# Performance work log

Hardware: AMD Instinct MI355X
Metric: run time of the kernel (lower is better)

Reference implementation:

```python
import jax, jax.numpy as jnp
from jax import lax

D_MODEL = 1024
BATCH = 16
SEQ = 256
DEPTH = 2
DEC_BATCH = 8
DEC_SEQ = 2048
PAST_LEN = 256

GRID_W = 64
EPS = 1e-6
MLA_HEADS = 4
Q_LORA = 384
KV_LORA = 256
QK_NOPE = 128
QK_ROPE = 64
V_HEAD = 128
MLA_WIDTH = MLA_HEADS * V_HEAD
ROPE_BASE = 10000.0
Q_BLOCK = 128
LRU_WIDTH = 512
LRU_BLOCKS = 4
LRU_BLOCK = LRU_WIDTH // LRU_BLOCKS
CONV_W = 4
CONV_LEFT = 2
LRU_C = 8.0
IN_COLS = Q_LORA + KV_LORA + QK_ROPE + 2 * LRU_WIDTH
IN_SPLITS = (Q_LORA, Q_LORA + KV_LORA, Q_LORA + KV_LORA + QK_ROPE, Q_LORA + KV_LORA + QK_ROPE + LRU_WIDTH)
POOL_WINDOWS = (2, 4, 8, 16)
POOL_GROUP = D_MODEL // len(POOL_WINDOWS)
PEER_HEADS = 8
N_KEYS = 128
N_EXPERTS = N_KEYS * N_KEYS
PEER_DKEY = 256
PEER_TOPK = 16
PEER_CHUNK = 128


def rmsnorm(x, g):
    xf = x.astype(jnp.float32)
    y = xf * lax.rsqrt(jnp.mean(xf * xf, axis=-1, keepdims=True) + EPS)
    return (y * g.astype(jnp.float32)).astype(x.dtype)


def ada_params(cvec, w_mod, b_mod):
    m = jax.nn.silu(cvec) @ w_mod + b_mod
    return jnp.split(m[:, None, :], 6, axis=-1)


def axial_rope(n_tok):
    n_rows = n_tok // GRID_W
    rows = jnp.repeat(jnp.arange(n_rows, dtype=jnp.float32), GRID_W)
    cols = jnp.tile(jnp.arange(GRID_W, dtype=jnp.float32), n_rows)
    axis_dim = QK_ROPE // 2
    inv_freq = ROPE_BASE ** (-jnp.arange(0, axis_dim, 2, dtype=jnp.float32) / axis_dim)
    ang = jnp.concatenate([rows[:, None] * inv_freq, cols[:, None] * inv_freq], axis=-1)
    return jnp.cos(ang), jnp.sin(ang)


def apply_rope(x, cos, sin):
    xf = x.astype(jnp.float32)
    x1, x2 = xf[..., 0::2], xf[..., 1::2]
    rot = jnp.stack([x1 * cos - x2 * sin, x1 * sin + x2 * cos], axis=-1)
    return rot.reshape(x.shape).astype(x.dtype)


def mla_attention(q_nope, q_rope, k_nope, k_rope, v):
    B, Sq, H, _ = q_nope.shape
    nb = Sq // Q_BLOCK
    scale = (QK_NOPE + QK_ROPE) ** -0.5

    def to_blocks(t):
        return jnp.moveaxis(t.reshape(B, nb, Q_BLOCK, *t.shape[2:]), 1, 0)

    def one_block(qs):
        qn, qr = qs
        s = (jnp.einsum('bqhd,bkhd->bhqk', qn, k_nope).astype(jnp.float32)
             + jnp.einsum('bqhd,bkd->bhqk', qr, k_rope).astype(jnp.float32)) * scale
        p = jax.nn.softmax(s, axis=-1).astype(v.dtype)
        return jnp.einsum('bhqk,bkhd->bqhd', p, v)

    out = lax.map(one_block, (to_blocks(q_nope), to_blocks(q_rope)))
    return jnp.moveaxis(out, 0, 1).reshape(B, Sq, H * V_HEAD)


def depthwise_conv(x, w, b):
    S = x.shape[1]
    xp = jnp.pad(x, ((0, 0), (CONV_LEFT, CONV_W - 1 - CONV_LEFT), (0, 0)))
    y = xp[:, 0:S] * w[0]
    for k in range(1, CONV_W):
        y = y + xp[:, k:k + S] * w[k]
    return y + b


def rglru_coeffs(x, w_r, b_r, w_i, b_i, lam):
    B, S, _ = x.shape
    xf = x.astype(jnp.float32)
    xb = xf.reshape(B, S, LRU_BLOCKS, LRU_BLOCK)
    r = jax.nn.sigmoid(jnp.einsum('bsnc,ncd->bsnd', xb, w_r.astype(jnp.float32)).reshape(B, S, LRU_WIDTH) + b_r)
    i = jax.nn.sigmoid(jnp.einsum('bsnc,ncd->bsnd', xb, w_i.astype(jnp.float32)).reshape(B, S, LRU_WIDTH) + b_i)
    log_a = -LRU_C * r * jax.nn.softplus(-lam.astype(jnp.float32))
    a = jnp.exp(log_a)
    bx = jnp.sqrt(-jnp.expm1(2.0 * log_a)) * (i * xf)
    return a, bx


def linear_scan(a, bx, h0, reverse):
    def combine(l, r):
        a_l, b_l = l
        a_r, b_r = r
        return a_l * a_r, a_r * b_l + b_r
    A, Bc = lax.associative_scan(combine, (a, bx), axis=1, reverse=reverse)
    return A * h0[:, None, :] + Bc


def attn_lru_mixer(h, w_in, g_q, w_uq, g_kv, w_ukv, conv_w, conv_b, w_rg, b_rg, w_ig, b_ig, lam, w_o, ctx=None):
    B, S, _ = h.shape
    cq, ckv, krope, ux, ug = jnp.split(h @ w_in, IN_SPLITS, axis=-1)
    q = (rmsnorm(cq, g_q) @ w_uq).reshape(B, S, MLA_HEADS, QK_NOPE + QK_ROPE)
    q_nope, q_rope = q[..., :QK_NOPE], q[..., QK_NOPE:]
    ckv = rmsnorm(ckv, g_kv)
    if ctx is None:
        ckv_keys, krope_keys = ckv, krope
    else:
        ctx_ckv, ctx_krope, ctx_lru = ctx
        cos, sin = axial_rope(S)
        q_rope = apply_rope(q_rope, cos[:, None, :], sin[:, None, :])
        ckv_keys = jnp.concatenate([ctx_ckv.astype(ckv.dtype), ckv], axis=1)
        krope_keys = jnp.concatenate([ctx_krope.astype(krope.dtype), apply_rope(krope, cos, sin)], axis=1)
    Sk = ckv_keys.shape[1]
    kv = (ckv_keys @ w_ukv).reshape(B, Sk, MLA_HEADS, QK_NOPE + V_HEAD)
    attn = mla_attention(q_nope, q_rope, kv[..., :QK_NOPE], krope_keys, kv[..., QK_NOPE:])
    xc = depthwise_conv(ux, conv_w, conv_b)
    a_f, b_f = rglru_coeffs(xc, w_rg[0], b_rg[0], w_ig[0], b_ig[0], lam[0])
    a_b, b_b = rglru_coeffs(xc, w_rg[1], b_rg[1], w_ig[1], b_ig[1], lam[1])
    if ctx is None:
        h0_f = jnp.zeros((B, LRU_WIDTH), jnp.float32)
        h0_b = jnp.zeros((B, LRU_WIDTH), jnp.float32)
    else:
        h0_f = ctx_lru[:, 0].astype(jnp.float32)
        h0_b = ctx_lru[:, 1].astype(jnp.float32)
    h_f = linear_scan(a_f, b_f, h0_f, reverse=False)
    h_b = linear_scan(a_b, b_b, h0_b, reverse=True)
    rec = ((h_f + h_b) * jax.nn.gelu(ug.astype(jnp.float32))).astype(attn.dtype)
    out = jnp.concatenate([attn, rec], axis=-1) @ w_o
    if ctx is None:
        return out, (ckv, krope, jnp.stack([h_f[:, -1], h_b[:, 0]], axis=1))
    return out, None


def pool_mixer(h, w_pool, s_pool):
    B, S, _ = h.shape
    hf = h.astype(jnp.float32)
    cs = jnp.pad(jnp.cumsum(hf, axis=1), ((0, 0), (1, 0), (0, 0)))
    t = jnp.arange(S)
    outs = []
    for g, w in enumerate(POOL_WINDOWS):
        lo = jnp.clip(t - w // 2, 0, S)
        hi = jnp.clip(t + w - w // 2, 0, S)
        csg = cs[..., g * POOL_GROUP:(g + 1) * POOL_GROUP]
        mean = (csg[:, hi] - csg[:, lo]) / (hi - lo).astype(jnp.float32)[None, :, None]
        outs.append(mean - hf[..., g * POOL_GROUP:(g + 1) * POOL_GROUP])
    d = jnp.stack(outs, axis=2)
    y = jnp.einsum('bsgc,gcd->bsgd', d, w_pool.astype(jnp.float32)).reshape(B, S, D_MODEL)
    return (y * s_pool).astype(h.dtype)


def peer_ffn(h, w_q, sub_keys, u, v):
    B, S, D = h.shape
    xs = h.reshape((B * S) // PEER_CHUNK, PEER_CHUNK, D)
    half = PEER_DKEY // 2

    def chunk(xc):
        q = (xc @ w_q).reshape(PEER_CHUNK, PEER_HEADS, 2, half)
        s = jnp.einsum('thpc,hpnc->thpn', q, sub_keys).astype(jnp.float32)
        sv, si = lax.top_k(s, PEER_TOPK)
        cand = sv[..., 0, :, None] + sv[..., 1, None, :]
        cidx = si[..., 0, :, None] * N_KEYS + si[..., 1, None, :]
        fv, fi = lax.top_k(cand.reshape(PEER_CHUNK, PEER_HEADS, PEER_TOPK * PEER_TOPK), PEER_TOPK)
        eidx = jnp.take_along_axis(cidx.reshape(PEER_CHUNK, PEER_HEADS, PEER_TOPK * PEER_TOPK), fi, axis=-1)
        gates = jax.nn.softmax(fv, axis=-1)
        ue = jnp.take(u, eidx, axis=0)
        ve = jnp.take(v, eidx, axis=0)
        act = jax.nn.gelu(jnp.einsum('thkd,td->thk', ue, xc).astype(jnp.float32))
        return jnp.einsum('thk,thkd->td', (gates * act).astype(xc.dtype), ve)

    return lax.map(chunk, xs).reshape(B, S, D)


def setup_inputs(seed: int = 0) -> dict:
    key = jax.random.key(seed)
    ks = iter(jax.random.split(key, 64))

    def nrm(shape, s):
        return jax.random.normal(next(ks), shape, jnp.float32) * s

    def gain(n):
        return 1.0 + nrm((n,), 0.05)

    def lam_init():
        a_c = jax.random.uniform(next(ks), (2, LRU_WIDTH), jnp.float32, 0.9, 0.999)
        a = a_c ** (1.0 / LRU_C)
        return jnp.log(a) - jnp.log1p(-a)

    d_in = D_MODEL ** -0.5
    inp = {}
    inp['x_prompt'] = nrm((BATCH, SEQ, D_MODEL), 1.0)
    inp['x_sample'] = nrm((DEC_BATCH, DEC_SEQ, D_MODEL), 1.0)
    inp['cache_ckv_l0'] = nrm((DEC_BATCH, PAST_LEN, KV_LORA), 1.0)
    inp['cache_krope_l0'] = nrm((DEC_BATCH, PAST_LEN, QK_ROPE), 1.0)
    inp['state_lru_l0'] = nrm((DEC_BATCH, 2, LRU_WIDTH), 0.5)
    inp['c'] = nrm((DEC_BATCH, D_MODEL), 1.0)
    inp['c_ctx'] = nrm((D_MODEL,), 1.0)
    inp['w_mod_l0'] = nrm((D_MODEL, 6 * D_MODEL), 0.5 * d_in)
    inp['b_mod_l0'] = nrm((6 * D_MODEL,), 0.01)
    inp['w_mod_l1'] = nrm((D_MODEL, 6 * D_MODEL), 0.5 * d_in)
    inp['b_mod_l1'] = nrm((6 * D_MODEL,), 0.01)
    inp['g_mix_l0'] = gain(D_MODEL)
    inp['g_ffn_l0'] = gain(D_MODEL)
    inp['g_mix_l1'] = gain(D_MODEL)
    inp['g_ffn_l1'] = gain(D_MODEL)
    inp['w_in_l0'] = nrm((D_MODEL, IN_COLS), d_in)
    inp['g_q_l0'] = gain(Q_LORA)
    inp['w_uq_l0'] = nrm((Q_LORA, MLA_HEADS * (QK_NOPE + QK_ROPE)), Q_LORA ** -0.5)
    inp['g_kv_l0'] = gain(KV_LORA)
    inp['w_ukv_l0'] = nrm((KV_LORA, MLA_HEADS * (QK_NOPE + V_HEAD)), KV_LORA ** -0.5)
    inp['conv_w_l0'] = nrm((CONV_W, LRU_WIDTH), CONV_W ** -0.5)
    inp['conv_b_l0'] = nrm((LRU_WIDTH,), 0.01)
    inp['w_rg_l0'] = nrm((2, LRU_BLOCKS, LRU_BLOCK, LRU_BLOCK), LRU_BLOCK ** -0.5)
    inp['b_rg_l0'] = nrm((2, LRU_WIDTH), 0.01)
    inp['w_ig_l0'] = nrm((2, LRU_BLOCKS, LRU_BLOCK, LRU_BLOCK), LRU_BLOCK ** -0.5)
    inp['b_ig_l0'] = nrm((2, LRU_WIDTH), 0.01)
    inp['lam_l0'] = lam_init()
    inp['w_o_l0'] = nrm((MLA_WIDTH + LRU_WIDTH, D_MODEL), (MLA_WIDTH + LRU_WIDTH) ** -0.5)
    inp['w_pool_l1'] = nrm((len(POOL_WINDOWS), POOL_GROUP, POOL_GROUP), POOL_GROUP ** -0.5)
    inp['s_pool_l1'] = 1.0 + nrm((D_MODEL,), 0.1)
    for l in range(DEPTH):
        inp['peer_wq_l%d' % l] = nrm((D_MODEL, PEER_HEADS * PEER_DKEY), d_in)
        inp['peer_keys_l%d' % l] = nrm((PEER_HEADS, 2, N_KEYS, PEER_DKEY // 2), (PEER_DKEY // 2) ** -0.5)
        inp['peer_u_l%d' % l] = nrm((N_EXPERTS, D_MODEL), d_in)
        inp['peer_v_l%d' % l] = nrm((N_EXPERTS, D_MODEL), PEER_HEADS ** -0.5)
    inp['g_final'] = gain(D_MODEL)
    return inp


def reference(x_prompt, x_sample, cache_ckv_l0, cache_krope_l0, state_lru_l0, c, c_ctx,
              w_mod_l0, b_mod_l0, w_mod_l1, b_mod_l1,
              g_mix_l0, g_ffn_l0, g_mix_l1, g_ffn_l1,
              w_in_l0, g_q_l0, w_uq_l0, g_kv_l0, w_ukv_l0, conv_w_l0, conv_b_l0,
              w_rg_l0, b_rg_l0, w_ig_l0, b_ig_l0, lam_l0, w_o_l0,
              w_pool_l1, s_pool_l1,
              peer_wq_l0, peer_keys_l0, peer_u_l0, peer_v_l0,
# ... rest of the reference not shown
```

## Files before the change

### kernel.hip

```cpp
#include <hip/hip_runtime.h>
#include <hip/hip_cooperative_groups.h>
#include <cstdio>
#include <cstdint>
namespace cg = cooperative_groups;


typedef unsigned short bf16_t;
typedef unsigned char u8_t;
typedef float f32x16 __attribute__((ext_vector_type(16)));
typedef float f32x2 __attribute__((ext_vector_type(2)));
typedef unsigned u32x4 __attribute__((ext_vector_type(4)));
typedef float f32x4v __attribute__((ext_vector_type(4)));

#define T_TOK 20480
#define T_CTX 4096
#define R_KEYS 22528
#define NSTAGE 19
#define NTHR 512
#define NWV 8
#define LAS __attribute__((address_space(3)))

#define XB_TMO      128
#define XB_XCNT(j)  (256  + 64 * (j))
#define XB_XSUB(j)  (1280 + 64 * (j))
// ... 778 lines not shown
}

#define N_ATT (64 + 256)
#define SCH 64
#define NCHK (T_TOK / SCH)
#define N_S1 (NCHK * 2)
__device__ void scan_s1_item(const Params& p, int it) {
    const int chunk = it >> 1, dc = (it & 1) * 512 + tidx(), dir = dc >> 9, ch = dc & 511;
    const int T0 = chunk * SCH;
    float A = 1.f, B = 0.f;
#pragma unroll 8
    for (int i = 0; i < SCH; ++i) {
        const int T = dir ? (T0 + SCH - 1 - i) : (T0 + i);
        const float av = 1.f - bf2f(p.a1m[((size_t)T * 2 + dir) * 512 + ch]), bv = bf2f(p.bxb[((size_t)T * 2 + dir) * 512 + ch]);
        A *= av; B = B * av + bv;
    }
    *(float2*)(p.agg + (((size_t)chunk * 2 + dir) * 512 + ch) * 2) = make_float2(A, B);
}

__device__ __forceinline__ int perm23(int r) { return (r & 0x13) | ((r & 4) << 1) | ((r & 8) >> 1); }
__device__ void attn_item_mfma(const Params& p, int it) {
    int seq, h, qb, Sk, T0, R0; size_t vbase;
    if (it < 64) { seq = it >> 2; h = it & 3; qb = 0; Sk = 256; T0 = seq * 256; R0 = seq * 256; vbase = (size_t)(seq * 4 + h) * 128 * 256; }
    else { const int u = it - 64; seq = u >> 5; h = (u >> 3) & 3; qb = u & 7; Sk = 2304; T0 = T_CTX + seq * 2048 + qb * 256; R0 = T_CTX + seq * 2304; vbase = (size_t)T_CTX * 512 + (size_t)(seq * 4 + h) * 128 * 2304; }
    const int tid = tidx(), lane = tid & 63, wid = tid >> 6, hl = lane >> 5, cl = lane & 31;
    bf16x8_t qf[12];
    {
        const bf16_t* qrow = p.q + (size_t)(T0 + 32 * wid + cl) * 768 + h * 192 + 8 * hl;
#pragma unroll
        for (int ks = 0; ks < 12; ++ks) qf[ks] = __builtin_bit_cast(bf16x8_t, *(const u32x4*)(qrow + 16 * ks));
        if (it >= 64) {
            const int sp = qb * 256 + 32 * wid + cl, gr = sp >> 6, gc = sp & 63;
#pragma unroll
            for (int ks = 8; ks < 12; ++ks) {
                const u32x4 w = __builtin_bit_cast(u32x4, qf[ks]); u32x4 o;
#pragma unroll
                for (int i = 0; i < 4; ++i) {
                    const int pr = 8 * (ks - 8) + 4 * hl + i;
                    const float cs = ks < 10 ? p.ropetab[gr * 16 + pr] : p.ropetab[1024 + gc * 16 + (pr - 16)];
                    const float sn = ks < 10 ? p.ropetab[512 + gr * 16 + pr] : p.ropetab[2048 + gc * 16 + (pr - 16)];
                    const float x0 = __uint_as_float(w[i] << 16), x1 = __uint_as_float(w[i] & 0xffff0000u);
                    o[i] = pack_bf16(x0 * cs - x1 * sn, x0 * sn + x1 * cs);
                }
                qf[ks] = __builtin_bit_cast(bf16x8_t, o);
            }
        }
    }
    f32x16 oacc[4];
#pragma unroll
    for (int d = 0; d < 4; ++d)
#pragma unroll
        for (int r = 0; r < 16; ++r) oacc[d][r] = 0.f;
    float m = -1e30f, lsum = 0.f;
    const bf16_t* gk = p.Kn + (size_t)(R0 + (tid >> 4)) * 512 + h * 128 + (tid & 15) * 8;
    const bf16_t* gr = p.kropek + (size_t)(R0 + (tid >> 3)) * 64 + (tid & 7) * 8;
    const bf16_t* gv = p.vT + vbase + (size_t)(tid >> 3) * Sk + (tid & 7) * 8;
    u32x4 rk[2], rr, rv[2];
    const int nt = Sk >> 6;
#pragma unroll
    for (int i = 0; i < 2; ++i) rk[i] = *(const u32x4*)(gk + (size_t)(32 * i) * 512);
    rr = *(const u32x4*)gr;
#pragma unroll
    for (int i = 0; i < 2; ++i) rv[i] = *(const u32x4*)(gv + (size_t)(64 * i) * Sk);
    __syncthreads();
    for (int t = 0; t < nt; ++t) {
#pragma unroll
        for (int i = 0; i < 2; ++i) *(u32x4*)(smem + ((tid & 15) >> 3) * 8192 + lds_off((tid >> 4) + 32 * i, tid & 7)) = rk[i];
        *(u32x4*)(smem + 16384 + lds_off(tid >> 3, tid & 7)) = rr;
#pragma unroll
        for (int i = 0; i < 2; ++i) *(u32x4*)(smem + 24576 + lds_off((tid >> 3) + 64 * i, tid & 7)) = rv[i];
        __syncthreads();
        if (t + 1 < nt) {
            const size_t ko = (size_t)(t + 1) * 64;
#pragma unroll
            for (int i = 0; i < 2; ++i) rk[i] = *(const u32x4*)(gk + (ko + 32 * i) * 512);
            rr = *(const u32x4*)(gr + ko * 64);
#pragma unroll
            for (int i = 0; i < 2; ++i) rv[i] = *(const u32x4*)(gv + (size_t)(64 * i) * Sk + ko);
        }
        f32x16 sacc[2];
#pragma unroll
        for (int kb = 0; kb < 2; ++kb) {
            __builtin_amdgcn_sched_barrier(0);
#pragma unroll
            for (int r = 0; r < 16; ++r) sacc[kb][r] = 0.f;
            const int krow = 32 * kb + perm23(cl);
#pragma unroll
            for (int ks = 0; ks < 12; ++ks) {
                const bf16x8_t kf = __builtin_bit_cast(bf16x8_t, *(const u32x4*)(smem + (ks >> 2) * 8192 + lds_off(krow, 2 * (ks & 3) + hl)));
                sacc[kb] = __builtin_amdgcn_mfma_f32_32x32x16_bf16(kf, qf[ks], sacc[kb], 0, 0, 0);
            }
        }
        float mx = sacc[0][0];
#pragma unroll
        for (int r = 1; r < 16; ++r) mx = fmaxf(mx, sacc[0][r]);
#pragma unroll
        for (int r = 0; r < 16; ++r) mx = fmaxf(mx, sacc[1][r]);
        mx = fmaxf(mx, __shfl_xor(mx, 32));
        const bool resc = !__all(mx - m <= 8.f);
        const float mn = resc ? fmaxf(m, mx) : m, alpha = resc ? __builtin_amdgcn_exp2f(m - mn) : 1.f;
        m = mn;
        float ps = 0.f;
        bf16x8_t pf[2][2];
#pragma unroll
        for (int kb = 0; kb < 2; ++kb)
#pragma unroll
            for (int s2 = 0; s2 < 2; ++s2) {
                float e[8];
#pragma unroll
                for (int j = 0; j < 8; ++j) { e[j] = __builtin_amdgcn_exp2f(sacc[kb][8 * s2 + j] - mn); ps += e[j]; }
                u32x4 w; w.x = pack_bf16(e[0], e[1]); w.y = pack_bf16(e[2], e[3]); w.z = pack_bf16(e[4], e[5]); w.w = pack_bf16(e[6], e[7]);
                pf[kb][s2] = __builtin_bit_cast(bf16x8_t, w);
            }
        lsum = lsum * alpha + ps;
        if (resc) {
#pragma unroll
            for (int d = 0; d < 4; ++d)
#pragma unroll
                for (int r = 0; r < 16; ++r) oacc[d][r] *= alpha;
        }
#pragma unroll
        for (int d = 0; d < 4; ++d) {
            __builtin_amdgcn_sched_barrier(0);
#pragma unroll
            for (int kb = 0; kb < 2; ++kb)
#pragma unroll
                for (int s2 = 0; s2 < 2; ++s2) {
                    const bf16x8_t vf = __builtin_bit_cast(bf16x8_t, *(const u32x4*)(smem + 24576 + lds_off(32 * d + cl, 4 * kb + 2 * s2 + hl)));
                    oacc[d] = __builtin_amdgcn_mfma_f32_32x32x16_bf16(vf, pf[kb][s2], oacc[d], 0, 0, 0);
                }
        }
        __builtin_amdgcn_sched_barrier(0);
        __syncthreads();
    }
    lsum += __shfl_xor(lsum, 32);
    const float inv = 1.f / lsum;
    bf16_t* dst = p.hbuf + (size_t)(T0 + 32 * wid + cl) * 1024 + h * 128 + 4 * hl;
#pragma unroll
    for (int d = 0; d < 4; ++d)
#pragma unroll
        for (int g = 0; g < 4; ++g) {
            uint2 w; w.x = pack_bf16(oacc[d][4 * g] * inv, oacc[d][4 * g + 1] * inv); w.y = pack_bf16(oacc[d][4 * g + 2] * inv, oacc[d][4 * g + 3] * inv);
            *(uint2*)(dst + 32 * d + 8 * g) = w;
        }
}
__device__ void st_attn_s1(const Params& p) {
    for (int item = blockIdx.x; item < N_ATT + N_S1; item += gridDim.x) {
        if (item < N_ATT) {
            attn_item_mfma(p, N_ATT - 1 - item);
        }
        else scan_s1_item(p, item - N_ATT);
    }
}

__device__ void st_scan3(const Params& p) {
    const int tid = tidx();
    float* hf = (float*)smem;
    float* hb = hf + SCH * 256;
    float* o_lru = p.out + 22282240;
    for (int item = blockIdx.x; item < NCHK * 2; item += gridDim.x) {
        const int chunk = item >> 1, cgp = item & 1, T0 = chunk * SCH;
        const TokInfo ti = tokinfo(T0);
        const int nch = ti.S / SCH, cpos = ti.s / SCH, c0 = chunk - cpos;
        const int dir = tid >> 8, ch = cgp * 256 + (tid & 255);
        float hcur = ti.smp ? p.state_lru[((size_t)ti.b * 2 + dir) * 512 + ch] : 0.f;
        if (dir == 0) { for (int cc = 0; cc < cpos; ++cc) { const float2 ab = *(const float2*)(p.agg + (((size_t)(c0 + cc) * 2 + 0) * 512 + ch) * 2); hcur = ab.x * hcur + ab.y; } }
        else { for (int cc = nch - 1; cc > cpos; --cc) { const float2 ab = *(const float2*)(p.agg + (((size_t)(c0 + cc) * 2 + 1) * 512 + ch) * 2); hcur = ab.x * hcur + ab.y; } }
        __syncthreads();
#pragma unroll 8
        for (int i = 0; i < SCH; ++i) {
            const int tl = dir ? SCH - 1 - i : i, T = T0 + tl;
            const float av = 1.f - bf2f(p.a1m[((size_t)T * 2 + dir) * 512 + ch]), bv = bf2f(p.bxb[((size_t)T * 2 + dir) * 512 + ch]);
            hcur = av * hcur + bv;
            (dir ? hb : hf)[tl * 256 + (tid & 255)] = hcur;
        }
        if (!ti.smp) {
            if (dir == 0 && cpos == nch - 1) o_lru[((size_t)ti.b * 2 + 0) * 512 + ch] = hcur;
            if (dir == 1 && cpos == 0) o_lru[((size_t)ti.b * 2 + 1) * 512 + ch] = hcur;
        }
        __syncthreads();
        for (int i = tid; i < SCH * 128; i += NTHR) {
            const int tl = i >> 7, c = (i & 127) * 2, T = T0 + tl, chh = cgp * 256 + c;
            const unsigned ugp = *(const unsigned*)(p.ug + (size_t)T * 512 + chh);
            const float g0 = gelu_tanh(__uint_as_float(ugp << 16)), g1 = gelu_tanh(__uint_as_float(ugp & 0xffff0000u));
            const float2 f = *(const float2*)(hf + tl * 256 + c), bb = *(const float2*)(hb + tl * 256 + c);
            *(unsigned*)(p.hbuf + (size_t)T * 1024 + 512 + chh) = pack_bf16((f.x + bb.x) * g0, (f.y + bb.y) * g1);
        }
    }
}

__device__ void st_gemm_o(const Params& p) {
    pg8::TileOrder S; S.nN = 4; S.total = 80 * 4; S.A = (const char*)p.hbuf; S.B = (const char*)p.wt_o; S.tA = (size_t)256 * 1024 * 2; S.tB = (size_t)256 * 1024 * 2;
    EpiStoreBf16 E; E.O = p.mix; E.ldc = 1024;
    pg8::gemm_phase<EpiStoreBf16, pg8::TileOrder, true, true>((LAS unsigned char*)smem, 1024, 1024, 1024, S, E);
}

__device__ __forceinline__ void ce_desc(float& a, float& b) { const float hi = fmaxf(a, b), lo = fminf(a, b); a = hi; b = lo; }
__device__ __forceinline__ void ins16(float (&top)[16], float x) {
#pragma unroll
    for (int i = 0; i < 16; ++i) { const float hi = fmaxf(top[i], x); x = fminf(top[i], x); top[i] = hi; }
}
__device__ __forceinline__ void bitonic_merge16(float (&v)[16]) {
#pragma unroll
    for (int j = 8; j >= 1; j >>= 1)
#pragma unroll
        for (int i = 0; i < 16; ++i) { const int l = i ^ j; if (l > i) ce_desc(v[i], v[l]); }
}
__device__ __forceinline__ void sort16(float (&v)[16]) {
#pragma unroll
    for (int k = 2; k <= 16; k <<= 1)
#pragma unroll
        for (int j = k >> 1; j >= 1; j >>= 1)
#pragma unroll
            for (int i = 0; i < 16; ++i) { const int l = i ^ j; if (l > i) { if ((i & k) == 0) ce_desc(v[i], v[l]); else ce_desc(v[l], v[i]); } }
}
__device__ __forceinline__ void merge_top16(float (&a)[16], const float (&b)[16]) {
#pragma unroll
    for (int i = 0; i < 16; ++i) a[i] = fmaxf(a[i], b[15 - i]);
    bitonic_merge16(a);
}
#define PKV(x) __uint_as_float(__float_as_uint(x) & 0xffffff80u)
#define CAND(i, j) __uint_as_float((__float_as_uint(PKV(top[0][i]) + PKV(top[1][j])) & 0xffffff00u) | (unsigned)((i) * 16 + (j)))
__device__ void st_peer_topk(const Params& p, int l) {
    __builtin_amdgcn_sched_barrier(0);
    const int half = tidx() >> 8, lane = tidx() & 63, wid = (tidx() >> 6) & 3, hl = lane >> 5, cl = lane & 31;
    for (int item = blockIdx.x; item < 80 * 8; item += gridDim.x) {
        const int lt = item >> 3, h = lt & 7, tm = 2 * ((lt >> 3) * 8 + (item & 7)) + half;
        const int T = tm * 128 + 32 * wid + cl;
        float top[2][16];
#pragma unroll
        for (int pp = 0; pp < 2; ++pp) {
            f32x16 acc[4][1];
            gemm_acc<4, 1, 1, 4>(p.keysb[l] + (size_t)(h * 2 + pp) * 128 * 128, 128, p.qp + (size_t)tm * 128 * 2048 + h * 256 + pp * 128, 2048, 128, acc);
#pragma unroll
            for (int i = 0; i < 4; ++i) {
                __builtin_amdgcn_sched_barrier(0);
                float g[16];
#pragma unroll
                for (int r = 0; r < 16; ++r) {
                    const int n = ACC_ROW(4, 0, i, r, hl);
                    g[r] = __uint_as_float((__float_as_uint(acc[i][0][r]) & 0xffffff80u) | (unsigned)n);
                }
                sort16(g);
                if (i == 0) {
#pragma unroll
                    for (int r = 0; r < 16; ++r) top[pp][r] = g[r];
                } else merge_top16(top[pp], g);
            }
            __builtin_amdgcn_sched_barrier(0);
            float oth[16];
#pragma unroll
            for (int i = 0; i < 16; ++i) oth[i] = __shfl_xor(top[pp][i], 32);
            merge_top16(top[pp], oth);
        }
        __builtin_amdgcn_sched_barrier(0);
        float fv[16], t2[16];
#pragma unroll
        for (int j = 0; j < 16; ++j) fv[j] = CAND(0, j);
        t2[15] = -INFINITY;
#pragma unroll
        for (int i = 1; i < 16; ++i) t2[i - 1] = CAND(i, 0);
        merge_top16(fv, t2);
        t2[0] = CAND(1, 1); t2[1] = CAND(1, 2); t2[2] = CAND(1, 3); t2[3] = CAND(1, 4); t2[4] = CAND(1, 5); t2[5] = CAND(1, 6); t2[6] = CAND(1, 7);
        t2[7] = CAND(2, 1); t2[8] = CAND(2, 2); t2[9] = CAND(2, 3); t2[10] = CAND(2, 4); t2[11] = CAND(3, 1); t2[12] = CAND(3, 2); t2[13] = CAND(3, 3);
        t2[14] = CAND(4, 1); t2[15] = CAND(4, 2);
        sort16(t2);
        merge_top16(fv, t2);
        ins16(fv, CAND(5, 1)); ins16(fv, CAND(6, 1)); ins16(fv, CAND(7, 1));
        unsigned* tab = (unsigned*)(smem + half * 65536) + (size_t)(tidx() & 255) * 8;
#pragma unroll
        for (int k = 0; k < 4; ++k) {
            tab[k] = (__float_as_uint(top[0][4 * k]) & 127u) | ((__float_as_uint(top[0][4 * k + 1]) & 127u) << 8) | ((__float_as_uint(top[0][4 * k + 2]) & 127u) << 16) | ((__float_as_uint(top[0][4 * k + 3]) & 127u) << 24);
            tab[4 + k] = (__float_as_uint(top[1][4 * k]) & 127u) | ((__float_as_uint(top[1][4 * k + 1]) & 127u) << 8) | ((__float_as_uint(top[1][4 * k + 2]) & 127u) << 16) | ((__float_as_uint(top[1][4 * k + 3]) & 127u) << 24);
        }
        const u8_t* tabb = (const u8_t*)tab;
        int fe[16];
#pragma unroll
        for (int i = 0; i < 16; ++i) {
            const unsigned code = __float_as_uint(fv[i]) & 255u;
            fe[i] = (int)tabb[code >> 4] * 128 + (int)tabb[16 + (code & 15u)];
            fv[i] = __uint_as_float(__float_as_uint(fv[i]) & 0xffffff00u);
        }
        float sum = 0.f, ev[16];
#pragma unroll
        for (int i = 0; i < 16; ++i) { ev[i] = __expf(fv[i] - fv[0]); sum += ev[i]; }
        const float inv = 1.f / sum;
        if (hl == 0) {
            float4* gp = (float4*)(p.gates + (size_t)T * 128 + h * 16); int4* ep = (int4*)(p.eidx + (size_t)T * 128 + h * 16);
#pragma unroll
            for (int i = 0; i < 4; ++i) { gp[i] = make_float4(ev[4 * i] * inv, ev[4 * i + 1] * inv, ev[4 * i + 2] * inv, ev[4 * i + 3] * inv); ep[i] = make_int4(fe[4 * i], fe[4 * i + 1], fe[4 * i + 2], fe[4 * i + 3]); }
        }
    }
}

__device__ void st_gemm_pq(const Params& p, int l) {
    pg8::TileOrder S; S.nN = 8; S.total = 80 * 8; S.A = (const char*)p.hbuf; S.B = (const char*)p.wt_pq[l]; S.tA = (size_t)256 * 1024 * 2; S.tB = (size_t)256 * 1024 * 2;
    EpiStoreBf16 E; E.O = p.qp; E.ldc = 2048;
    pg8::gemm_phase<EpiStoreBf16, pg8::TileOrder, true, true>((LAS unsigned char*)smem, 1024, 1024, 1024, S, E);
    asm volatile("s_waitcnt vmcnt(0)" ::: "memory");
    __syncthreads();
    st_peer_topk(p, l);
}

#define FP4X(dw, b) __builtin_amdgcn_cvt_scalef32_pk_f32_fp4(dw, 1.0f, b)
#define FP4B(dw, b) __builtin_amdgcn_cvt_scalef32_pk_bf16_fp4(dw, 1.0f, b)
__device__ void st_peer_gather(const Params& p, int l) {
    const int lane = tidx() & 63, wid = __builtin_amdgcn_readfirstlane(tidx() >> 6), g = lane >> 3, pc = lane & 7;
    const u8_t* U = p.u8[l]; const u8_t* V = p.v8[l]; const float* SU = p.su[l]; const float* SV = p.sv[l];
    const bool b0 = (lane & 1) != 0, b1 = (lane & 2) != 0, b2 = (lane & 4) != 0, b3 = (lane & 8) != 0;
    const int stride = gridDim.x * NWV, Tfirst = blockIdx.x * NWV + wid;
    const int ka = 16 * g + pc, kb = ka + 8;
#pragma unroll 1
    for (int c = 0; c < 4; ++c) {
#pragma unroll 1
        for (int T = Tfirst; T < T_TOK; T += stride) {
            int ev[16];
            { const int4* ep = (const int4*)(p.eidx + (size_t)T * 128 + 16 * g);
#pragma unroll
              for (int q = 0; q < 4; ++q) { const int4 t = ep[q]; ev[4 * q] = t.x; ev[4 * q + 1] = t.y; ev[4 * q + 2] = t.z; ev[4 * q + 3] = t.w; } }
            const u32x4 hh4 = *(const u32x4*)(p.hqh + (size_t)T * 128 + c * 32 + pc * 4), hl4 = *(const u32x4*)(p.hql + (size_t)T * 128 + c * 32 + pc * 4);
            u32x4 r[16];
#pragma unroll
            for (int i = 0; i < 16; ++i) {
                r[i] = *(const u32x4*)(U + ((unsigned)ev[i] * 512u + (unsigned)(c * 128 + pc * 16)));
            }
            float za = 0.f, zb = 0.f;
            if (c > 0) { za = p.zbuf[(size_t)T * 128 + ka]; zb = p.zbuf[(size_t)T * 128 + kb]; }
#pragma unroll
            for (int hh = 0; hh < 2; ++hh) {
                float d[8];
#pragma unroll
                for (int ii = 0; ii < 8; ++ii) {
                    int ah = 0, al = 0;
#pragma unroll
                    for (int q = 0; q < 4; ++q) { ah = __builtin_amdgcn_sdot8((int)r[8 * hh + ii][q], (int)hh4[q], ah, false); al = __builtin_amdgcn_sdot8((int)r[8 * hh + ii][q], (int)hl4[q], al, false); }
                    d[ii] = (float)(ah * 16 + al);
                }
                float a4[4], a2[2];
#pragma unroll
                for (int j = 0; j < 4; ++j) { const float kp = b2 ? d[j + 4] : d[j], sn = b2 ? d[j] : d[j + 4]; a4[j] = kp + DPP_F(sn, 0x141); }
#pragma unroll
                for (int j = 0; j < 2; ++j) { const float kp = b1 ? a4[j + 2] : a4[j], sn = b1 ? a4[j] : a4[j + 2]; a2[j] = kp + DPP_F(sn, 0x4E); }
                const float kp = b0 ? a2[1] : a2[0], sn = b0 ? a2[0] : a2[1];
                const float z = kp + DPP_F(sn, 0xB1);
                if (hh == 0) za += z; else zb += z;
            }
            if (c < 3) { p.zbuf[(size_t)T * 128 + ka] = za; p.zbuf[(size_t)T * 128 + kb] = zb; }
            else {
                const int ea = p.eidx[(size_t)T * 128 + ka], eb = p.eidx[(size_t)T * 128 + kb];
                const float ga = p.gates[(size_t)T * 128 + ka], gb = p.gates[(size_t)T * 128 + kb];
                const float hs = p.hsc[T];
                p.wbuf[(size_t)T * 128 + ka] = ga * gelu_tanh(za * (SU[ea] * hs)) * SV[ea];
                p.wbuf[(size_t)T * 128 + kb] = gb * gelu_tanh(zb * (SU[eb] * hs)) * SV[eb];
            }
        }
    }
    asm volatile("s_waitcnt vmcnt(0)" ::: "memory");
#pragma unroll 1
    for (int c = 0; c < 4; ++c) {
#pragma unroll 1
        for (int T = Tfirst; T < T_TOK; T += stride) {
            int ev[16]; float wv[16];
            { const int4* ep = (const int4*)(p.eidx + (size_t)T * 128 + 16 * g); const float4* wp = (const float4*)(p.wbuf + (size_t)T * 128 + 16 * g);
#pragma unroll
              for (int q = 0; q < 4; ++q) { const int4 t = ep[q]; ev[4 * q] = t.x; ev[4 * q + 1] = t.y; ev[4 * q + 2] = t.z; ev[4 * q + 3] = t.w;
                                            const float4 u = wp[q]; wv[4 * q] = u.x; wv[4 * q + 1] = u.y; wv[4 * q + 2] = u.z; wv[4 * q + 3] = u.w; } }
            u32x4 r[16];
#pragma unroll
            for (int i = 0; i < 16; ++i) {
                r[i] = *(const u32x4*)(V + ((unsigned)ev[i] * 512u + (unsigned)(c * 128 + pc * 16)));
            }
            f32x2 acc2[16];
#pragma unroll
            for (int j = 0; j < 16; ++j) acc2[j] = (f32x2){0.f, 0.f};
#pragma unroll
            for (int i = 0; i < 16; ++i) {
                const f32x2 wk2 = {wv[i], wv[i]};
#pragma unroll
                for (int q = 0; q < 4; ++q) {
                    acc2[4 * q] = FP4X(r[i][q], 0) * wk2 + acc2[4 * q]; acc2[4 * q + 1] = FP4X(r[i][q], 1) * wk2 + acc2[4 * q + 1];
                    acc2[4 * q + 2] = FP4X(r[i][q], 2) * wk2 + acc2[4 * q + 2]; acc2[4 * q + 3] = FP4X(r[i][q], 3) * wk2 + acc2[4 * q + 3];
                }
                __builtin_amdgcn_sched_barrier(0);
            }
            float acc[32];
#pragma unroll
            for (int j = 0; j < 16; ++j) { acc[2 * j] = acc2[j].x; acc[2 * j + 1] = acc2[j].y; }
            float s1[16], s2[8], s3[4];
#pragma unroll
            for (int j = 0; j < 16; ++j) { const u32x2 rr = __builtin_amdgcn_permlane32_swap(__float_as_uint(acc[j]), __float_as_uint(acc[j + 16]), false, false); s1[j] = __uint_as_float(rr[0]) + __uint_as_float(rr[1]); }
#pragma unroll
            for (int j = 0; j < 8; ++j) { const u32x2 rr = __builtin_amdgcn_permlane16_swap(__float_as_uint(s1[j]), __float_as_uint(s1[j + 8]), false, false); s2[j] = __uint_as_float(rr[0]) + __uint_as_float(rr[1]); }
#pragma unroll
            for (int j = 0; j < 4; ++j) { const float kp = b3 ? s2[j + 4] : s2[j], sn = b3 ? s2[j] : s2[j + 4]; s3[j] = kp + DPP_F(sn, 0x128); }
            *(uint2*)(p.mix + (size_t)T * 1024 + c * 256 + pc * 32 + g * 4) = make_uint2(pack_bf16(s3[0], s3[1]), pack_bf16(s3[2], s3[3]));
        }
    }
    asm volatile("s_waitcnt vmcnt(0)" ::: "memory");
#pragma unroll 1
    for (int T = Tfirst; T < T_TOK; T += stride) {
        const TokInfo ti = tokinfo(T);
        const int cb = lane * 16;
        float o16[16];
        { const uint4* op = (const uint4*)(p.mix + (size_t)T * 1024 + cb); float t8[8]; unpack8(op[0], t8);
#pragma unroll
          for (int j = 0; j < 8; ++j) o16[j] = t8[j];
          unpack8(op[1], t8);
#pragma unroll
          for (int j = 0; j < 8; ++j) o16[8 + j] = t8[j]; }
        bf16_t* xr = p.xres + (size_t)T * 1024 + cb;
        const float* gt = modv(p, l, ti.mi, 5) + cb;
        float xn[16]; float ss = 0.f;
        { const uint4* xp = (const uint4*)xr; float t8[8]; unpack8(xp[0], t8);
#pragma unroll
          for (int j = 0; j < 8; ++j) xn[j] = t8[j] + gt[j] * o16[j];
          unpack8(xp[1], t8);
#pragma unroll
          for (int j = 0; j < 8; ++j) xn[8 + j] = t8[j] + gt[8 + j] * o16[8 + j]; }
#pragma unroll
        for (int j = 0; j < 16; ++j) ss += xn[j] * xn[j];
        ss = wave_sum(ss);
        const float rstd = rsqrtf(ss * (1.f / 1024.f) + 1e-6f);
        if (l == 0) {
#pragma unroll
            for (int j = 0; j < 1; ++j) { uint4* xw = (uint4*)xr;
                xw[0] = make_uint4(pack_bf16(xn[0], xn[1]), pack_bf16(xn[2], xn[3]), pack_bf16(xn[4], xn[5]), pack_bf16(xn[6], xn[7]));
                xw[1] = make_uint4(pack_bf16(xn[8], xn[9]), pack_bf16(xn[10], xn[11]), pack_bf16(xn[12], xn[13]), pack_bf16(xn[14], xn[15])); }
            const float* sh = modv(p, 1, ti.mi, 0) + cb; const float* sc = modv(p, 1, ti.mi, 1) + cb; const float* gg = p.g_mix[1] + cb;
            unsigned w[8];
#pragma unroll
            for (int j = 0; j < 8; ++j) w[j] = pack_bf16(xn[2 * j] * rstd * gg[2 * j] * (1.f + sc[2 * j]) + sh[2 * j], xn[2 * j + 1] * rstd * gg[2 * j + 1] * (1.f + sc[2 * j + 1]) + sh[2 * j + 1]);
            uint4* dd = (uint4*)(p.h3 + (size_t)T * 1024 + cb);
            dd[0] = make_uint4(w[0], w[1], w[2], w[3]); dd[1] = make_uint4(w[4], w[5], w[6], w[7]);
        } else {
            const float* gg = p.g_final + cb;
            float* y = p.out + (size_t)T * 1024 + cb;
#pragma unroll
            for (int j = 0; j < 4; ++j) *(float4*)(y + 4 * j) = make_float4(xn[4 * j] * rstd * gg[4 * j], xn[4 * j + 1] * rstd * gg[4 * j + 1], xn[4 * j + 2] * rstd * gg[4 * j + 2], xn[4 * j + 3] * rstd * gg[4 * j + 3]);
        }
    }
}

template <int W>
__device__ __forceinline__ void pool_tok(const Params& p, int T, int ck) {
    const TokInfo ti = tokinfo(T);
    const bf16_t* base = p.h3 + (size_t)(T - ti.s) * 1024 + ck * 8;
    uint4 raw[W];
#pragma unroll
    for (int k = 0; k < W; ++k) {
        const int t2 = ti.s - W / 2 + k;
        raw[k] = (t2 >= 0 && t2 < ti.S) ? *(const uint4*)(base + (size_t)t2 * 1024) : make_uint4(0u, 0u, 0u, 0u);
    }
    float acc[8];
#pragma unroll
    for (int j = 0; j < 8; ++j) acc[j] = 0.f;
#pragma unroll
    for (int k = 0; k < W; ++k) { float f[8]; unpack8(raw[k], f);
#pragma unroll
        for (int j = 0; j < 8; ++j) acc[j] += f[j]; }
    float c[8]; unpack8(raw[W / 2], c);
    const int lo = max(ti.s - W / 2, 0), hi = min(ti.s + W / 2, ti.S);
    const float inv = 1.f / (float)(hi - lo);
    uint4 o;
    o.x = pack_bf16(acc[0] * inv - c[0], acc[1] * inv - c[1]); o.y = pack_bf16(acc[2] * inv - c[2], acc[3] * inv - c[3]);
    o.z = pack_bf16(acc[4] * inv - c[4], acc[5] * inv - c[5]); o.w = pack_bf16(acc[6] * inv - c[6], acc[7] * inv - c[7]);
    *(uint4*)(p.hbuf + (size_t)T * 1024 + ck * 8) = o;
}
__device__ void st_pool(const Params& p) {
    const int tid = tidx(), lane = tid & 63, wv = tid >> 6, g = wv & 3, ck = g * 32 + (lane & 31), tsub = (wv >> 2) * 2 + (lane >> 5);
    const int per = (T_TOK + gridDim.x - 1) / gridDim.x, Tb = blockIdx.x * per, Te = min(Tb + per, T_TOK);
    for (int T = Tb + tsub; T < Te; T += 4) {
        if (g == 0) pool_tok<2>(p, T, ck); else if (g == 1) pool_tok<4>(p, T, ck); else if (g == 2) pool_tok<8>(p, T, ck); else pool_tok<16>(p, T, ck);
    }
}

__device__ void st_gemm_pool(const Params& p) {
    struct OrderPool {
        const char* A; const char* B;
        __device__ __forceinline__ bool next(int i, pg8::Unit& u) const {
            const int item = blockIdx.x + i * gridDim.x; if (item >= 80 * 4) return false;
            const int lt = item >> 3; u.pn = lt & 3; u.pm = (lt >> 2) * 8 + (item & 7);
            u.A = A + (size_t)u.pm * 256 * 1024 * 2 + (size_t)u.pn * 256 * 2; u.B = B + (size_t)u.pn * 256 * 256 * 2; return true;
        }
    } S; S.A = (const char*)p.hbuf; S.B = (const char*)p.wt_pool;
    EpiStoreBf16 E; E.O = p.mix; E.ldc = 1024;
    pg8::gemm_phase<EpiStoreBf16, OrderPool, true, true>((LAS unsigned char*)smem, 1024, 256, 256, S, E);
}

__device__ __forceinline__ void run_stage(const Params& p, int s) {
#ifdef ONLY_STAGE
    if (s != ONLY_STAGE) return;
#endif
    switch (s) {
        case 0: st_prologue(p); break;
        case 1: st_norm<0>(p, 0, 0, p.g_mix[0], p.hbuf); break;
        case 2: st_gemm1(p); break;
        case 3: st_postproj(p); break;
        case 4: st_gemm234(p); break;
        case 18: st_gates(p); break;
        case 5: st_attn_s1(p); break;
        case 6: st_scan3(p); break;
        case 7: st_gemm_o(p); break;
        case 8: st_resnorm<1>(p, 0); break;
        case 9: st_gemm_pq(p, 0); break;
        case 11: st_peer_gather(p, 0); break;
        case 12: st_pool(p); break;
        case 13: st_gemm_pool(p); break;
        case 14: st_resnorm<0>(p, 1); break;
        case 15: st_gemm_pq(p, 1); break;
        case 17: st_peer_gather(p, 1); break;
        default: break;
    }
}

__global__ void __launch_bounds__(NTHR, 2) fwd_mega(Params p) {
    cg::grid_group grid = cg::this_grid();
    volatile LAS unsigned* st = (volatile LAS unsigned*)(smem + 131072);
    if (threadIdx.x == 0) { st[0] = 0; st[1] = 0; st[2] = 0; st[3] = 0; }
    wtab_init();
    __syncthreads();
    XcdBarrier b = xcd_barrier_post(p.bar, st);
    if (p.bar == nullptr) grid.sync();
#ifndef REP_MASK
#define REP_MASK 0
#endif
#define MK_ST(k) run_stage(p, k); if ((REP_MASK >> (k)) & 1) { xcd_barrier(b); run_stage(p, k); } if ((k) != 17) xcd_barrier(b);
    MK_ST(0) MK_ST(1) MK_ST(2) MK_ST(3) run_stage(p, 4); MK_ST(18) MK_ST(5) MK_ST(6) MK_ST(7) MK_ST(8) MK_ST(9) MK_ST(11) MK_ST(12) MK_ST(13) MK_ST(14) MK_ST(15) MK_ST(17)
}

extern "C" void kernel_launch(void* const* d_in, const int* in_sizes, int n_in, void* d_out, int out_size, void* d_ws, size_t ws_size, hipStream_t stream) {
    constexpr size_t kDynLds = 131072 + 512;
    static int grid_blocks = 0;
    if (!grid_blocks) {
        int dev = 0, cus = 0, per_cu = 0;
        (void)hipGetDevice(&dev);
        (void)hipDeviceGetAttribute(&cus, hipDeviceAttributeMultiprocessorCount, dev);
        (void)hipFuncSetAttribute((const void*)fwd_mega, hipFuncAttributeMaxDynamicSharedMemorySize, (int)kDynLds);
        (void)hipOccupancyMaxActiveBlocksPerMultiprocessor(&per_cu, fwd_mega, NTHR, kDynLds);
        if (per_cu > 1) per_cu = 1;
        if (per_cu < 1) per_cu = 1;
        grid_blocks = cus * per_cu;
    }
    Params p{};
    const float* const* in = (const float* const*)d_in;
    p.x_prompt = in[0]; p.x_sample = in[1]; p.cache_ckv = in[2]; p.cache_krope = in[3]; p.state_lru = in[4]; p.c = in[5]; p.c_ctx = in[6];
    p.w_mod[0] = in[7]; p.b_mod[0] = in[8]; p.w_mod[1] = in[9]; p.b_mod[1] = in[10];
    p.g_mix[0] = in[11]; p.g_ffn[0] = in[12]; p.g_mix[1] = in[13]; p.g_ffn[1] = in[14];
    p.w_in = in[15]; p.g_q = in[16]; p.w_uq = in[17]; p.g_kv = in[18]; p.w_ukv = in[19]; p.conv_w = in[20]; p.conv_b = in[21];
    p.w_rg = in[22]; p.b_rg = in[23]; p.w_ig = in[24]; p.b_ig = in[25]; p.lam = in[26]; p.w_o = in[27]; p.w_pool = in[28]; p.s_pool = in[29];
    p.peer_wq[0] = in[30]; p.peer_keys[0] = in[31]; p.peer_u[0] = in[32]; p.peer_v[0] = in[33];
    p.peer_wq[1] = in[34]; p.peer_keys[1] = in[35]; p.peer_u[1] = in[36]; p.peer_v[1] = in[37];
    p.g_final = in[38];
    p.out = (float*)d_out;
    char* base = (char*)d_ws; size_t off = 0;
    auto take = [&](size_t bytes) { char* r = base + off; off += (bytes + 255) & ~(size_t)255; return r; };
    const size_t MiB = 1u << 20;
    p.bar = (unsigned*)take(16384);
    p.mod = (float*)take((size_t)2 * 9 * 6144 * 4);
    p.ropetab = (float*)take(3072 * 4); p.spl = (float*)take(1024 * 4);
    p.wt_in = (bf16_t*)take((size_t)NW_IN * 2); p.wt_uq = (bf16_t*)take((size_t)NW_UQ * 2); p.wt_ukv = (bf16_t*)take((size_t)NW_UKV * 2);
    p.wt_gate = (bf16_t*)take((size_t)NW_GATE * 2); p.wt_o = (bf16_t*)take((size_t)NW_O * 2); p.wt_pool = (bf16_t*)take((size_t)NW_POOL * 2);
    p.wt_pq[0] = (bf16_t*)take((size_t)NW_PQ * 2); p.wt_pq[1] = (bf16_t*)take((size_t)NW_PQ * 2);
    p.keysb[0] = (bf16_t*)take((size_t)NW_KEYS * 2); p.keysb[1] = (bf16_t*)take((size_t)NW_KEYS * 2);
    for (int l = 0; l < 2; ++l) { p.u8[l] = (u8_t*)take(16 * MiB); p.v8[l] = (u8_t*)take(16 * MiB); p.su[l] = (float*)take(65536); p.sv[l] = (float*)take(65536); }
    char* regX = take(80 * MiB);
    char* regQ = take(80 * MiB);
    char* regH = take(40 * MiB);
    p.P = (bf16_t*)regX; p.a = (float*)regX; p.a1m = (bf16_t*)regX; p.xres = (bf16_t*)regX;
    p.bxb = (bf16_t*)regQ; p.q = (bf16_t*)(regQ + 40 * MiB); p.agg = (float*)(regQ + 70 * MiB); p.qp = (bf16_t*)regQ; p.h3 = (bf16_t*)regQ;
    p.hbuf = (bf16_t*)regH;
    p.cqn = (bf16_t*)take((size_t)T_TOK * 384 * 2); p.ckvk = (bf16_t*)take((size_t)R_KEYS * 256 * 2); p.kropek = (bf16_t*)take((size_t)R_KEYS * 64 * 2);
    p.xc = (bf16_t*)take((size_t)T_TOK * 512 * 2); p.ug = (bf16_t*)take((size_t)T_TOK * 512 * 2);
    p.mix = p.xc;
    p.Kn = (bf16_t*)take((size_t)R_KEYS * 512 * 2); p.vT = (bf16_t*)take((size_t)R_KEYS * 512 * 2);
    p.zbuf = (float*)p.vT; p.wbuf = p.zbuf + (size_t)T_TOK * 128;
    p.hqh = (unsigned*)p.cqn; p.hql = (unsigned*)p.ckvk; p.hsc = (float*)p.kropek;
    p.gates = (float*)p.Kn; p.eidx = (int*)((char*)p.Kn + (size_t)T_TOK * 128 * 4);
    if (off > ws_size) fprintf(stderr, "workspace too small: need %zu have %zu\n", off, ws_size);
    (void)hipMemsetAsync(d_ws, 0, 16384, stream);
    void* args[] = {&p};
    hipError_t e = hipLaunchCooperativeKernel((void*)fwd_mega, dim3(grid_blocks), dim3(NTHR), args, kDynLds, stream);
    if (e != hipSuccess) fprintf(stderr, "cooperative launch failed: %s (grid %d)\n", hipGetErrorString(e), grid_blocks);
}
```

Baseline: 1.693 ms.

## Stage PEER gather indices and partial sums in LDS per wave token batch

The PEER gather stage now processes tokens in per-wave batches of GT_TPW. For each batch it loads the expert indices once into LDS, pre-scaled to byte offsets, and keeps the running U-dot partial sums and the final expert weights in LDS rather than in the global zbuf and wbuf buffers. The loop order changes from all tokens per chunk to all chunks per token batch. This removes repeated global index loads and the global round-trips for partial sums and weights. The cost is LDS use (10 KB per wave, 80 KB per block), which may limit occupancy, plus a wave barrier per batch.

```diff
diff --git a/kernel.hip b/kernel.hip
--- a/kernel.hip
+++ b/kernel.hip
@@ -1104,6 +1104,7 @@
     st_peer_topk(p, l);
 }
 
+#define GT_TPW 10
 #define FP4X(dw, b) __builtin_amdgcn_cvt_scalef32_pk_f32_fp4(dw, 1.0f, b)
 #define FP4B(dw, b) __builtin_amdgcn_cvt_scalef32_pk_bf16_fp4(dw, 1.0f, b)
 __device__ void st_peer_gather(const Params& p, int l) {
@@ -1112,91 +1113,100 @@
     const bool b0 = (lane & 1) != 0, b1 = (lane & 2) != 0, b2 = (lane & 4) != 0, b3 = (lane & 8) != 0;
     const int stride = gridDim.x * NWV, Tfirst = blockIdx.x * NWV + wid;
     const int ka = 16 * g + pc, kb = ka + 8;
+    LAS unsigned* eo_l = (LAS unsigned*)(smem + wid * (GT_TPW * 1024));
+    LAS float* zw_l = (LAS float*)(smem + wid * (GT_TPW * 1024) + GT_TPW * 512);
 #pragma unroll 1
-    for (int c = 0; c < 4; ++c) {
+    for (int Tr = Tfirst; Tr < T_TOK; Tr += stride * GT_TPW) {
+#pragma unroll
+        for (int k = 0; k < GT_TPW; ++k) {
+            const int T = Tr + k * stride;
+            if (T < T_TOK) { const int2 e = *(const int2*)(p.eidx + (size_t)T * 128 + 2 * lane); *(LAS u32x2*)(eo_l + k * 128 + 2 * lane) = (u32x2){(unsigned)e.x * 512u, (unsigned)e.y * 512u}; }
+        }
+        __builtin_amdgcn_wave_barrier();
 #pragma unroll 1
-        for (int T = Tfirst; T < T_TOK; T += stride) {
-            int ev[16];
-            { const int4* ep = (const int4*)(p.eidx + (size_t)T * 128 + 16 * g);
-#pragma unroll
-              for (int q = 0; q < 4; ++q) { const int4 t = ep[q]; ev[4 * q] = t.x; ev[4 * q + 1] = t.y; ev[4 * q + 2] = t.z; ev[4 * q + 3] = t.w; } }
-            const u32x4 hh4 = *(const u32x4*)(p.hqh + (size_t)T * 128 + c * 32 + pc * 4), hl4 = *(const u32x4*)(p.hql + (size_t)T * 128 + c * 32 + pc * 4);
-            u32x4 r[16];
-#pragma unroll
-            for (int i = 0; i < 16; ++i) {
-                r[i] = *(const u32x4*)(U + ((unsigned)ev[i] * 512u + (unsigned)(c * 128 + pc * 16)));
-            }
-            float za = 0.f, zb = 0.f;
-            if (c > 0) { za = p.zbuf[(size_t)T * 128 + ka]; zb = p.zbuf[(size_t)T * 128 + kb]; }
-#pragma unroll
-            for (int hh = 0; hh < 2; ++hh) {
-                float d[8];
-#pragma unroll
-                for (int ii = 0; ii < 8; ++ii) {
-                    int ah = 0, al = 0;
-#pragma unroll
-                    for (int q = 0; q < 4; ++q) { ah = __builtin_amdgcn_sdot8((int)r[8 * hh + ii][q], (int)hh4[q], ah, false); al = __builtin_amdgcn_sdot8((int)r[8 * hh + ii][q], (int)hl4[q], al, false); }
-                    d[ii] = (float)(ah * 16 + al);
-                }
-                float a4[4], a2[2];
-#pragma unroll
-                for (int j = 0; j < 4; ++j) { const float kp = b2 ? d[j + 4] : d[j], sn = b2 ? d[j] : d[j + 4]; a4[j] = kp + DPP_F(sn, 0x141); }
-#pragma unroll
-                for (int j = 0; j < 2; ++j) { const float kp = b1 ? a4[j + 2] : a4[j], sn = b1 ? a4[j] : a4[j + 2]; a2[j] = kp + DPP_F(sn, 0x4E); }
-                const float kp = b0 ? a2[1] : a2[0], sn = b0 ? a2[0] : a2[1];
-                const float z = kp + DPP_F(sn, 0xB1);
-                if (hh == 0) za += z; else zb += z;
-            }
-            if (c < 3) { p.zbuf[(size_t)T * 128 + ka] = za; p.zbuf[(size_t)T * 128 + kb] = zb; }
-            else {
-                const int ea = p.eidx[(size_t)T * 128 + ka], eb = p.eidx[(size_t)T * 128 + kb];
-                const float ga = p.gates[(size_t)T * 128 + ka], gb = p.gates[(size_t)T * 128 + kb];
-                const float hs = p.hsc[T];
-                p.wbuf[(size_t)T * 128 + ka] = ga * gelu_tanh(za * (SU[ea] * hs)) * SV[ea];
-                p.wbuf[(size_t)T * 128 + kb] = gb * gelu_tanh(zb * (SU[eb] * hs)) * SV[eb];
-            }
-        }
-    }
-    asm volatile("s_waitcnt vmcnt(0)" ::: "memory");
+        for (int c = 0; c < 4; ++c) {
 #pragma unroll 1
-    for (int c = 0; c < 4; ++c) {
+            for (int k = 0; k < GT_TPW; ++k) {
+                const int T = Tr + k * stride;
+                if (T >= T_TOK) break;
+                u32x4 eo[4];
+#pragma unroll
+                for (int q = 0; q < 4; ++q) eo[q] = *(LAS const u32x4*)(eo_l + k * 128 + 16 * g + 4 * q);
+                const u32x4 hh4 = *(const u32x4*)(p.hqh + (size_t)T * 128 + c * 32 + pc * 4), hl4 = *(const u32x4*)(p.hql + (size_t)T * 128 + c * 32 + pc * 4);
+                u32x4 r[16];
+#pragma unroll
+                for (int i = 0; i < 16; ++i) r[i] = *(const u32x4*)(U + (eo[i >> 2][i & 3] + (unsigned)(c * 128 + pc * 16)));
+                float za = 0.f, zb = 0.f;
+                if (c > 0) { za = zw_l[k * 128 + ka]; zb = zw_l[k * 128 + kb]; }
+#pragma unroll
+                for (int hh = 0; hh < 2; ++hh) {
+                    float d[8];
+#pragma unroll
+                    for (int ii = 0; ii < 8; ++ii) {
+                        int ah = 0, al = 0;
+#pragma unroll
+                        for (int q = 0; q < 4; ++q) { ah = __builtin_amdgcn_sdot8((int)r[8 * hh + ii][q], (int)hh4[q], ah, false); al = __builtin_amdgcn_sdot8((int)r[8 * hh + ii][q], (int)hl4[q], al, false); }
+                        d[ii] = (float)(ah * 16 + al);
+                    }
+                    float a4[4], a2[2];
+#pragma unroll
+                    for (int j = 0; j < 4; ++j) { const float kp = b2 ? d[j + 4] : d[j], sn = b2 ? d[j] : d[j + 4]; a4[j] = kp + DPP_F(sn, 0x141); }
+#pragma unroll
+                    for (int j = 0; j < 2; ++j) { const float kp = b1 ? a4[j + 2] : a4[j], sn = b1 ? a4[j] : a4[j + 2]; a2[j] = kp + DPP_F(sn, 0x4E); }
+                    const float kp = b0 ? a2[1] : a2[0], sn = b0 ? a2[0] : a2[1];
+                    const float z = kp + DPP_F(sn, 0xB1);
+                    if (hh == 0) za += z; else zb += z;
+                }
+                if (c < 3) { zw_l[k * 128 + ka] = za; zw_l[k * 128 + kb] = zb; }
+                else {
+                    const unsigned ea = eo_l[k * 128 + ka] >> 9, eb = eo_l[k * 128 + kb] >> 9;
+                    const float ga = p.gates[(size_t)T * 128 + ka], gb = p.gates[(size_t)T * 128 + kb];
+                    const float hs = p.hsc[T];
+                    zw_l[k * 128 + ka] = ga * gelu_tanh(za * (SU[ea] * hs)) * SV[ea];
+                    zw_l[k * 128 + kb] = gb * gelu_tanh(zb * (SU[eb] * hs)) * SV[eb];
+                }
+            }
+        }
+        __builtin_amdgcn_wave_barrier();
 #pragma unroll 1
-        for (int T = Tfirst; T < T_TOK; T += stride) {
-            int ev[16]; float wv[16];
-            { const int4* ep = (const int4*)(p.eidx + (size_t)T * 128 + 16 * g); const float4* wp = (const float4*)(p.wbuf + (size_t)T * 128 + 16 * g);
-#pragma unroll
-              for (int q = 0; q < 4; ++q) { const int4 t = ep[q]; ev[4 * q] = t.x; ev[4 * q + 1] = t.y; ev[4 * q + 2] = t.z; ev[4 * q + 3] = t.w;
-                                            const float4 u = wp[q]; wv[4 * q] = u.x; wv[4 * q + 1] = u.y; wv[4 * q + 2] = u.z; wv[4 * q + 3] = u.w; } }
-            u32x4 r[16];
-#pragma unroll
-            for (int i = 0; i < 16; ++i) {
-                r[i] = *(const u32x4*)(V + ((unsigned)ev[i] * 512u + (unsigned)(c * 128 + pc * 16)));
-            }
-            f32x2 acc2[16];
-#pragma unroll
-            for (int j = 0; j < 16; ++j) acc2[j] = (f32x2){0.f, 0.f};
-#pragma unroll
-            for (int i = 0; i < 16; ++i) {
-                const f32x2 wk2 = {wv[i], wv[i]};
-#pragma unroll
-                for (int q = 0; q < 4; ++q) {
-                    acc2[4 * q] = FP4X(r[i][q], 0) * wk2 + acc2[4 * q]; acc2[4 * q + 1] = FP4X(r[i][q], 1) * wk2 + acc2[4 * q + 1];
-                    acc2[4 * q + 2] = FP4X(r[i][q], 2) * wk2 + acc2[4 * q + 2]; acc2[4 * q + 3] = FP4X(r[i][q], 3) * wk2 + acc2[4 * q + 3];
-                }
-                __builtin_amdgcn_sched_barrier(0);
-            }
-            float acc[32];
-#pragma unroll
-            for (int j = 0; j < 16; ++j) { acc[2 * j] = acc2[j].x; acc[2 * j + 1] = acc2[j].y; }
-            float s1[16], s2[8], s3[4];
-#pragma unroll
-            for (int j = 0; j < 16; ++j) { const u32x2 rr = __builtin_amdgcn_permlane32_swap(__float_as_uint(acc[j]), __float_as_uint(acc[j + 16]), false, false); s1[j] = __uint_as_float(rr[0]) + __uint_as_float(rr[1]); }
-#pragma unroll
-            for (int j = 0; j < 8; ++j) { const u32x2 rr = __builtin_amdgcn_permlane16_swap(__float_as_uint(s1[j]), __float_as_uint(s1[j + 8]), false, false); s2[j] = __uint_as_float(rr[0]) + __uint_as_float(rr[1]); }
-#pragma unroll
-            for (int j = 0; j < 4; ++j) { const float kp = b3 ? s2[j + 4] : s2[j], sn = b3 ? s2[j] : s2[j + 4]; s3[j] = kp + DPP_F(sn, 0x128); }
-            *(uint2*)(p.mix + (size_t)T * 1024 + c * 256 + pc * 32 + g * 4) = make_uint2(pack_bf16(s3[0], s3[1]), pack_bf16(s3[2], s3[3]));
-        }
+        for (int c = 0; c < 4; ++c) {
+#pragma unroll 1
+            for (int k = 0; k < GT_TPW; ++k) {
+                const int T = Tr + k * stride;
+                if (T >= T_TOK) break;
+                u32x4 eo[4]; f32x4v wv[4];
+#pragma unroll
+                for (int q = 0; q < 4; ++q) { eo[q] = *(LAS const u32x4*)(eo_l + k * 128 + 16 * g + 4 * q); wv[q] = *(LAS const f32x4v*)(zw_l + k * 128 + 16 * g + 4 * q); }
+                u32x4 r[16];
+#pragma unroll
+                for (int i = 0; i < 16; ++i) r[i] = *(const u32x4*)(V + (eo[i >> 2][i & 3] + (unsigned)(c * 128 + pc * 16)));
+                f32x2 acc2[16];
+#pragma unroll
+                for (int j = 0; j < 16; ++j) acc2[j] = (f32x2){0.f, 0.f};
+#pragma unroll
+                for (int i = 0; i < 16; ++i) {
+                    const f32x2 wk2 = {wv[i >> 2][i & 3], wv[i >> 2][i & 3]};
+#pragma unroll
+                    for (int q = 0; q < 4; ++q) {
+                        acc2[4 * q] = FP4X(r[i][q], 0) * wk2 + acc2[4 * q]; acc2[4 * q + 1] = FP4X(r[i][q], 1) * wk2 + acc2[4 * q + 1];
+                        acc2[4 * q + 2] = FP4X(r[i][q], 2) * wk2 + acc2[4 * q + 2]; acc2[4 * q + 3] = FP4X(r[i][q], 3) * wk2 + acc2[4 * q + 3];
+                    }
+                    __builtin_amdgcn_sched_barrier(0);
+                }
+                float acc[32];
+#pragma unroll
+                for (int j = 0; j < 16; ++j) { acc[2 * j] = acc2[j].x; acc[2 * j + 1] = acc2[j].y; }
+                float s1[16], s2[8], s3[4];
+#pragma unroll
+                for (int j = 0; j < 16; ++j) { const u32x2 rr = __builtin_amdgcn_permlane32_swap(__float_as_uint(acc[j]), __float_as_uint(acc[j + 16]), false, false); s1[j] = __uint_as_float(rr[0]) + __uint_as_float(rr[1]); }
+#pragma unroll
+                for (int j = 0; j < 8; ++j) { const u32x2 rr = __builtin_amdgcn_permlane16_swap(__float_as_uint(s1[j]), __float_as_uint(s1[j + 8]), false, false); s2[j] = __uint_as_float(rr[0]) + __uint_as_float(rr[1]); }
+#pragma unroll
+                for (int j = 0; j < 4; ++j) { const float kp = b3 ? s2[j + 4] : s2[j], sn = b3 ? s2[j] : s2[j + 4]; s3[j] = kp + DPP_F(sn, 0x128); }
+                *(uint2*)(p.mix + (size_t)T * 1024 + c * 256 + pc * 32 + g * 4) = make_uint2(pack_bf16(s3[0], s3[1]), pack_bf16(s3[2], s3[3]));
+            }
+        }
+        __builtin_amdgcn_wave_barrier();
     }
     asm volatile("s_waitcnt vmcnt(0)" ::: "memory");
 #pragma unroll 1
```

After: 1.640 ms. 3.1% less time.
